# Optimization experiments

Measured on AMD Instinct MI355X. Metric: run time of the kernel, lower is better.

The kernel has to match this reference:

```python
import math
import jax
import jax.numpy as jnp
from jax import lax
import numpy as np

D_MODEL = 1024
BATCH = 2
SEQ = 8192
DEPTH = 2

GRID_W = 64
CTX_LEN = 256
EPS = 1e-6
LB_FLOOR = 1e-30
F32 = jnp.float32
CHUNK = 64
Q_BLOCK = 128

GDN_HEADS = 4
GDN_DK = 128
GDN_DV = 128
GDN_KEY = GDN_HEADS * GDN_DK
GDN_VAL = GDN_HEADS * GDN_DV
CONV_K = 3

MLA_HEADS = 4
MLA_Q_RANK = 384
MLA_KV_RANK = 256
MLA_NOPE = 128
MLA_ROPE = 64
MLA_V = 128
MLA_SCALE = (MLA_NOPE + MLA_ROPE) ** -0.5
ROPE_BASE = 10000.0
ROPE_NF = MLA_ROPE // 4

HG_HEADS = 4
HG_DK = 128
HG_DV = 128
HG_KEY = HG_HEADS * HG_DK
HG_VAL = HG_HEADS * HG_DV

N_BRANCH = 3
BRANCH_W = GDN_VAL
D_FF = 2816
N_MOD = 9

IN_SIZES = (GDN_KEY, GDN_KEY, GDN_VAL, GDN_VAL, 2 * GDN_HEADS, 2 * GDN_HEADS,
            MLA_Q_RANK, MLA_KV_RANK, MLA_ROPE,
            HG_KEY, 2 * HG_KEY, HG_VAL, HG_VAL,
            N_BRANCH * D_MODEL)
IN_COLS = sum(IN_SIZES)


def rms_norm(x, w):
    xf = x.astype(F32)
    y = xf * lax.rsqrt(jnp.mean(xf * xf, axis=-1, keepdims=True) + EPS)
    return (y * w.astype(F32)).astype(x.dtype)


def l2_normalize(x):
    return x * lax.rsqrt(jnp.sum(x * x, axis=-1, keepdims=True) + EPS)


def modulate(h, shift, scale):
    return h * (1 + scale) + shift


def split_heads(t, n_heads):
    b, s, _ = t.shape
    return t.reshape(b, s, n_heads, -1).transpose(0, 2, 1, 3)


def merge_heads(t):
    b, h, s, d = t.shape
    return t.transpose(0, 2, 1, 3).reshape(b, s, h * d)


def swiglu(h, w_i, w_o):
    gate, up = jnp.split(h @ w_i, 2, axis=-1)
    return (jax.nn.silu(gate) * up) @ w_o


def ffn_sublayer(x, mod, pre_w, post_w, w_i, w_o):
    shift, scale, gate = mod
    h = modulate(rms_norm(x, pre_w), shift, scale)
    return x + 0.5 * gate * rms_norm(swiglu(h, w_i, w_o), post_w)


def short_conv(x, w):
    pad = CONV_K // 2
    t = x.shape[1]
    xp = jnp.pad(x, ((0, 0), (pad, pad), (0, 0)))
    return jax.nn.silu(sum(xp[:, j:j + t] * w[j] for j in range(CONV_K)))


def to_chunks(t):
    b, h, n = t.shape[:3]
    t = t.reshape(b, h, n // CHUNK, CHUNK, *t.shape[3:])
    return jnp.moveaxis(t, 2, 0)


def from_chunks(t):
    t = jnp.moveaxis(t, 0, 2)
    return t.reshape(t.shape[0], t.shape[1], -1, *t.shape[4:])


def masked_decay(diff, mask):
    return jnp.where(mask, jnp.exp(jnp.where(mask, diff, 0.0)), 0.0)


def gdn_chunk_scan(s0, q, k, v, g, beta):
    incl = jnp.tril(jnp.ones((CHUNK, CHUNK), bool))
    strict = jnp.tril(jnp.ones((CHUNK, CHUNK), bool), -1)
    eye = jnp.eye(CHUNK, dtype=F32)

    def step(s, inp):
        qc, kc, vc, gc, bc = inp
        gcum = jnp.cumsum(gc, axis=-1)
        dmask = masked_decay(gcum[..., :, None] - gcum[..., None, :], incl)
        kb = kc * bc[..., None]
        a = jnp.where(strict, jnp.einsum('bhid,bhjd->bhij', kb, kc) * dmask, 0.0)
        m = eye + a
        u = lax.linalg.triangular_solve(m, vc * bc[..., None], left_side=True, lower=True, unit_diagonal=True)
        w = lax.linalg.triangular_solve(m, kb * jnp.exp(gcum)[..., None], left_side=True, lower=True, unit_diagonal=True)
        v_new = u - jnp.einsum('bhck,bhkv->bhcv', w, s)
        attn = jnp.einsum('bhid,bhjd->bhij', qc, kc) * dmask
        o = (jnp.einsum('bhck,bhkv->bhcv', qc * jnp.exp(gcum)[..., None], s)
             + jnp.einsum('bhij,bhjv->bhiv', attn, v_new))
        g_last = gcum[..., -1:]
        s = (s * jnp.exp(g_last)[..., None]
             + jnp.einsum('bhck,bhcv->bhkv', kc * jnp.exp(g_last - gcum)[..., None], v_new))
        return s, o

    s, o = lax.scan(step, s0, tuple(to_chunks(t) for t in (q, k, v, g, beta)))
    return from_chunks(o), s


def gla_chunk_scan(s0, q, k, v, g):
    incl = jnp.tril(jnp.ones((CHUNK, CHUNK), bool))[:, :, None]

    def step(s, inp):
        qc, kc, vc, gc = inp
        gcum = jnp.cumsum(gc, axis=-2)
        rel = masked_decay(gcum[..., :, None, :] - gcum[..., None, :, :], incl)
        attn = jnp.einsum('bhik,bhjk,bhijk->bhij', qc, kc, rel)
        o = (jnp.einsum('bhck,bhkv->bhcv', qc * jnp.exp(gcum), s)
             + jnp.einsum('bhij,bhjv->bhiv', attn, vc))
        g_last = gcum[..., -1:, :]
        s = (s * jnp.exp(g_last)[..., 0, :, None]
             + jnp.einsum('bhck,bhcv->bhkv', kc * jnp.exp(g_last - gcum), vc))
        return s, o

    s, o = lax.scan(step, s0, tuple(to_chunks(t) for t in (q, k, v, g)))
    return from_chunks(o), s


def bidirectional_scan(scan_fn, s0, ctx_fwd, lat_fwd, ctx_bwd, lat_bwd):
    flip = lambda t: jnp.flip(t, axis=2)
    oc_f, sc_f = scan_fn(s0, *ctx_fwd)
    ol_f, _ = scan_fn(sc_f, *lat_fwd)
    oc_b, sc_b = scan_fn(s0, *[flip(t) for t in ctx_bwd])
    ol_b, _ = scan_fn(sc_b, *[flip(t) for t in lat_bwd])
    return oc_f + flip(oc_b), ol_f + flip(ol_b)


def gdn_branch(p_ctx, p_lat, conv_w, a_log, dt_bias, norm_w):
    def prep(q, k, v, a, b):
        bsz, t = q.shape[:2]
        qkv = short_conv(jnp.concatenate([q, k, v], axis=-1), conv_w).astype(F32)
        q, k, v = jnp.split(qkv, [GDN_KEY, 2 * GDN_KEY], axis=-1)
        q = l2_normalize(split_heads(q, GDN_HEADS)) * GDN_DK ** -0.5
        k = l2_normalize(split_heads(k, GDN_HEADS))
        v = split_heads(v, GDN_HEADS)
        a = a.astype(F32).reshape(bsz, t, 2, GDN_HEADS)
        b = b.astype(F32).reshape(bsz, t, 2, GDN_HEADS)
        g = -jnp.exp(a_log.astype(F32)) * jax.nn.softplus(a + dt_bias.astype(F32))
        beta = jax.nn.sigmoid(b)
        g = jnp.transpose(g, (2, 0, 3, 1))
        beta = jnp.transpose(beta, (2, 0, 3, 1))
        return (q, k, v, g[0], beta[0]), (q, k, v, g[1], beta[1])

    c_fwd, c_bwd = prep(p_ctx[0], p_ctx[1], p_ctx[2], p_ctx[4], p_ctx[5])
    l_fwd, l_bwd = prep(p_lat[0], p_lat[1], p_lat[2], p_lat[4], p_lat[5])
    s0 = jnp.zeros((p_lat[0].shape[0], GDN_HEADS, GDN_DK, GDN_DV), F32)
    oc, ol = bidirectional_scan(gdn_chunk_scan, s0, c_fwd, l_fwd, c_bwd, l_bwd)

    def readout(o, gate):
        y = rms_norm(o, norm_w) * jax.nn.silu(split_heads(gate, GDN_HEADS).astype(F32))
        return merge_heads(y).astype(gate.dtype)

    return readout(oc, p_ctx[3]), readout(ol, p_lat[3])


def axial_rope_tables(n):
    rows = n // GRID_W
    row = jnp.repeat(jnp.arange(rows, dtype=F32), GRID_W)
    col = jnp.tile(jnp.arange(GRID_W, dtype=F32), rows)
    inv = ROPE_BASE ** (-jnp.arange(ROPE_NF, dtype=F32) / ROPE_NF)
    ang = jnp.stack([row[:, None] * inv, col[:, None] * inv], axis=1)
    return jnp.cos(ang), jnp.sin(ang)


def apply_axial_rope(x, cos, sin):
    xs = x.astype(F32).reshape(*x.shape[:-1], 2, 2, ROPE_NF)
    x1, x2 = xs[..., 0, :], xs[..., 1, :]
    c, s = cos[:, None], sin[:, None]
    out = jnp.stack([x1 * c - x2 * s, x2 * c + x1 * s], axis=-2)
    return out.reshape(x.shape).astype(x.dtype)


def softmax_attention(q, k, v):
    s = jnp.einsum('bqhd,bkhd->bhqk', q, k).astype(F32) * MLA_SCALE
    p = jax.nn.softmax(s, axis=-1).astype(v.dtype)
    o = jnp.einsum('bhqk,bkhd->bqhd', p, v)
    return o.reshape(o.shape[0], o.shape[1], -1)


def mla_branch(p_ctx, p_lat, q_norm_w, kv_norm_w, w_q_b, w_kv_b, cos, sin):
    def qkv(qa, kva, kr, rotate):
        bsz, t = qa.shape[:2]
        q = (rms_norm(qa, q_norm_w) @ w_q_b).reshape(bsz, t, MLA_HEADS, MLA_NOPE + MLA_ROPE)
        kv = (rms_norm(kva, kv_norm_w) @ w_kv_b).reshape(bsz, t, MLA_HEADS, MLA_NOPE + MLA_V)
        q_nope, q_rope = q[..., :MLA_NOPE], q[..., MLA_NOPE:]
        k_nope, v = kv[..., :MLA_NOPE], kv[..., MLA_NOPE:]
        k_rope = kr[:, :, None, :]
        if rotate:
            q_rope = apply_axial_rope(q_rope, cos, sin)
            k_rope = apply_axial_rope(k_rope, cos, sin)
        q = jnp.concatenate([q_nope, q_rope], axis=-1)
        k = jnp.concatenate([k_nope, jnp.broadcast_to(k_rope, (bsz, t, MLA_HEADS, MLA_ROPE))], axis=-1)
        return q, k, v

    qc, kc, vc = qkv(*p_ctx, False)
    ql, kl, vl = qkv(*p_lat, True)
    y_ctx = softmax_attention(qc, kc, vc)
    k_all = jnp.concatenate([kc, kl], axis=1)
    v_all = jnp.concatenate([vc, vl], axis=1)
    bsz, n = ql.shape[:2]
    qb = jnp.moveaxis(ql.reshape(bsz, n // Q_BLOCK, Q_BLOCK, MLA_HEADS, -1), 1, 0)
    ob = lax.map(lambda qblk: softmax_attention(qblk, k_all, v_all), qb)
    y_lat = jnp.moveaxis(ob, 0, 1).reshape(bsz, n, MLA_HEADS * MLA_V)
    return y_ctx, y_lat


def hgrn2_branch(p_ctx, p_lat, lb, norm_w):
    lb = lb.astype(F32)
    log_lb = jnp.log(jnp.maximum(lb, LB_FLOOR))
    log_1m_lb = jnp.log1p(-lb)

    def prep(q, f, i):
        bsz, t = q.shape[:2]
        f = f.astype(F32).reshape(bsz, t, 2, HG_KEY)
        log_f = jnp.logaddexp(log_lb, log_1m_lb + jax.nn.log_sigmoid(f))
        k = (1 - lb) * jax.nn.sigmoid(-f)
        q = split_heads(q.astype(F32), HG_HEADS) * HG_DK ** -0.5
        v = split_heads(i.astype(F32), HG_HEADS)
        return tuple((q, split_heads(k[:, :, d], HG_HEADS), v, split_heads(log_f[:, :, d], HG_HEADS))
                     for d in range(2))

    c_fwd, c_bwd = prep(p_ctx[0], p_ctx[1], p_ctx[2])
    l_fwd, l_bwd = prep(p_lat[0], p_lat[1], p_lat[2])
    s0 = jnp.zeros((p_lat[0].shape[0], HG_HEADS, HG_DK, HG_DV), F32)
    oc, ol = bidirectional_scan(gla_chunk_scan, s0, c_fwd, l_fwd, c_bwd, l_bwd)

    def readout(o, gate):
        y = rms_norm(o, norm_w) * jax.nn.silu(split_heads(gate, HG_HEADS).astype(F32))
        return merge_heads(y).astype(gate.dtype)

    return readout(oc, p_ctx[3]), readout(ol, p_lat[3])

# ... rest of the reference not shown
```

## Files before the change

### kernel.hip

```cpp
#include <hip/hip_runtime.h>
#include <hip/hip_cooperative_groups.h>
#include <cstdint>
#include <cstdio>
namespace cg = cooperative_groups;

typedef unsigned short bf16_t;
typedef short bf16x8 __attribute__((ext_vector_type(8)));
typedef float f32x16 __attribute__((ext_vector_type(16)));
typedef float f32x4 __attribute__((ext_vector_type(4)));
typedef float f32x2 __attribute__((ext_vector_type(2)));
typedef unsigned u32x4 __attribute__((ext_vector_type(4)));
typedef unsigned u32x2 __attribute__((ext_vector_type(2)));
#define DEV __device__ __forceinline__

#ifndef COOP
#define COOP 1
#endif
#ifndef PROBE_SCAN_ONLY
#define PROBE_SCAN_ONLY 0
#endif
#ifndef PROBE_DUP_S
#define PROBE_DUP_S -1
#define PROBE_DUP_S2 -1
#endif
// ... 75 lines not shown
  x += __int_as_float(__builtin_amdgcn_update_dpp(0, __float_as_int(x), 0x4E, 0xf, 0xf, true));
  x += __int_as_float(__builtin_amdgcn_update_dpp(0, __float_as_int(x), 0x141, 0xf, 0xf, true));
  x += __int_as_float(__builtin_amdgcn_update_dpp(0, __float_as_int(x), 0x140, 0xf, 0xf, true));
  return x;
}
DEV int TIDX() { int t = __builtin_amdgcn_workitem_id_x(); asm volatile("" : "+v"(t)); return t; }
DEV int sel_of(int r) { return r < TL ? (r >> 13) : 2; }
DEV int kx_of(int r) { return r < TL ? (r & 8191) : 8192 + ((r - TL) & 255); }
DEV int batch_of(int r) { return r < TL ? (r >> 13) : ((r - TL) >> 8); }
DEV int swz(int row, int ch) { return row * 128 + (((ch ^ (row >> 1)) & 7) << 4); }


DEV int vblock() { const int G = gridDim.x, j = blockIdx.x; return (G & 7) ? j : (j & 7) * (G >> 3) + (j >> 3); }
DEV void tile_map(int idx, int MT, int NT, int& mt, int& nt) {
  const int nig = 8 * NT, g = idx / nig, fm = g * 8, gsz = (MT - fm) < 8 ? (MT - fm) : 8, r = idx - g * nig;
  mt = fm + r % gsz; nt = r / gsz;
}


#define XB_TMO      128
#define XB_XCNT(j)  (256  + 64 * (j))
#define XB_XSUB(j)  (1280 + 64 * (j))
#define XB_XGEN(j)  (2304 + 64 * (j))
#define XB_TOP      3328
#define XB_TOPGEN   3392
#define XCD_BAR_WORDS 3456
#define XB_SPIN_CAP (1u << 22)
#define LAS __attribute__((address_space(3)))
static_assert(XCD_BAR_WORDS * 4 <= BAR_BYTES, "barrier words");
DEV unsigned xb_ld(unsigned* p) { return __hip_atomic_load(p, __ATOMIC_RELAXED, __HIP_MEMORY_SCOPE_AGENT); }
DEV unsigned xb_add(unsigned* p, unsigned v) { return __hip_atomic_fetch_add(p, v, __ATOMIC_RELAXED, __HIP_MEMORY_SCOPE_AGENT); }
DEV unsigned xb_xcc_id() { return (unsigned)__builtin_amdgcn_s_getreg((3 << 11) | 20) & 0xFu; }
#define XB_SPIN(cond, bar) do { unsigned _sp = 0; while (cond) { __builtin_amdgcn_s_sleep(1); \
    if ((++_sp & 255u) == 0u) { if (xb_ld(&(bar)[XB_TMO])) break; if (_sp > XB_SPIN_CAP) { atomicAdd(&(bar)[XB_TMO], 1u); break; } } } } while (0)
struct XcdBarrier { unsigned* bar; unsigned x; volatile LAS unsigned* st; };
DEV XcdBarrier xcd_barrier_post(unsigned* bar, volatile LAS unsigned* st) {
  XcdBarrier b; b.bar = bar; b.x = xb_xcc_id(); b.st = st;
  if (__builtin_amdgcn_workitem_id_x() == 0) (void)xb_add(&bar[XB_XCNT(b.x)], 1u);
  return b;
}
DEV void xcd_barrier_complete(unsigned* bar, unsigned x, unsigned& nloc, unsigned& nx) {
  const unsigned G = gridDim.x;
  unsigned sum, cnt, mine, sp = 0u;
  for (;;) {
    sum = 0u; cnt = 0u; mine = 0u;
#pragma unroll
    for (unsigned j = 0; j < 16; ++j) { const unsigned c = xb_ld(&bar[XB_XCNT(j)]); sum += c; cnt += (c > 0u) ? 1u : 0u; mine = (j == x) ? c : mine; }
    if (sum == G) break;
    __builtin_amdgcn_s_sleep(1);
    if ((++sp & 255u) == 0u) { if (xb_ld(&bar[XB_TMO])) break; if (sp > XB_SPIN_CAP) { atomicAdd(&bar[XB_TMO], 1u); break; } }
  }
  nloc = mine > 0u ? mine : 1u; nx = cnt > 0u ? cnt : 1u;
}
DEV void xcd_barrier(const XcdBarrier& b) {
  asm volatile("s_waitcnt vmcnt(0)" ::: "memory");
  __syncthreads();
  if (__builtin_amdgcn_workitem_id_x() == 0) {
    unsigned* bar = b.bar;
    __builtin_amdgcn_s_waitcnt(0);
    unsigned nloc = b.st[0], nx = b.st[1];
    if (nloc == 0u) { xcd_barrier_complete(bar, b.x, nloc, nx); b.st[0] = nloc; b.st[1] = nx; }
    const unsigned old = xb_add(&bar[XB_XSUB(b.x)], 1u);
    const unsigned gen = old / nloc;
    if (old + 1u == (gen + 1u) * nloc) {
      __builtin_amdgcn_fence(__ATOMIC_RELEASE, "agent");
      asm volatile("s_waitcnt vmcnt(0)" ::: "memory");
      const unsigned og = xb_add(&bar[XB_TOP], 1u);
      const unsigned tg = og / nx;
      if (og + 1u == (tg + 1u) * nx) xb_add(&bar[XB_TOPGEN], 1u);
      else XB_SPIN(xb_ld(&bar[XB_TOPGEN]) == tg, bar);
      __builtin_amdgcn_fence(__ATOMIC_ACQUIRE, "agent");
      xb_add(&bar[XB_XGEN(b.x)], 1u);
      asm volatile("s_waitcnt vmcnt(0)" ::: "memory");
    } else {
      XB_SPIN(xb_ld(&bar[XB_XGEN(b.x)]) == gen, bar);
      __builtin_amdgcn_fence(__ATOMIC_ACQUIRE, "agent");
      asm volatile("s_waitcnt vmcnt(0)" ::: "memory");
    }
  }
  __syncthreads();
}

#if COOP
#define GRID_SYNC() xcd_barrier(xb)
#else
#define GRID_SYNC()
#endif

template <int BN>
DEV void gemm_core_reg(const bf16_t* __restrict__ A, int lda, const bf16_t* __restrict__ B, int ldb, int K, f32x16 (&acc)[2][BN / 64], char* lds) {
  constexpr int NB = BN / 64, NBL = BN / 32;
  constexpr int A_BYTES = 128 * 128, ST = A_BYTES + BN * 128;
  const int tid = TIDX(), lane = tid & 63, wid = tid >> 6, wr = wid >> 1, wc = wid & 1;
  const int lrow = tid >> 3, lch = tid & 7;
  u32x4 ra[2][4], rb[2][NBL];
  const bf16_t* ap = A + (size_t)lrow * lda + lch * 8;
  const bf16_t* bp = B + (size_t)lrow * ldb + lch * 8;
  const int nk = K >> 6;
#define GC_LOAD(set, k0) do { _Pragma("unroll") for (int i = 0; i < 4; ++i) ra[set][i] = *(const u32x4*)(ap + (size_t)(32 * i) * lda + (k0)); \
    _Pragma("unroll") for (int i = 0; i < NBL; ++i) rb[set][i] = *(const u32x4*)(bp + (size_t)(32 * i) * ldb + (k0)); } while (0)
#define GC_STORE(stage, set) do { char* st_ = lds + (stage) * ST; _Pragma("unroll") for (int i = 0; i < 4; ++i) *(u32x4*)(st_ + swz(lrow + 32 * i, lch)) = ra[set][i]; \
    _Pragma("unroll") for (int i = 0; i < NBL; ++i) *(u32x4*)(st_ + A_BYTES + swz(lrow + 32 * i, lch)) = rb[set][i]; } while (0)
#define GC_COMPUTE(stage) do { const char* cur = lds + (stage) * ST; _Pragma("unroll") for (int ks = 0; ks < 4; ++ks) { const int ch = ks * 2 + (lane >> 5); bf16x8 af[2], bfr[NB]; \
    _Pragma("unroll") for (int mi = 0; mi < 2; ++mi) af[mi] = *(const bf16x8*)(cur + swz(wr * 64 + mi * 32 + (lane & 31), ch)); \
    _Pragma("unroll") for (int ni = 0; ni < NB; ++ni) bfr[ni] = *(const bf16x8*)(cur + A_BYTES + swz(wc * (BN / 2) + ni * 32 + (lane & 31), ch)); \
    _Pragma("unroll") for (int mi = 0; mi < 2; ++mi) _Pragma("unroll") for (int ni = 0; ni < NB; ++ni) acc[mi][ni] = __builtin_amdgcn_mfma_f32_32x32x16_bf16(bfr[ni], af[mi], acc[mi][ni], 0, 0, 0); } } while (0)
  GC_LOAD(0, 0);
  GC_STORE(0, 0);
  if (nk > 1) GC_LOAD(1, 64);
  __syncthreads();
  for (int kt = 0; kt < nk; kt += 2) {
    if (kt + 2 < nk) GC_LOAD(0, (kt + 2) * 64);
    __builtin_amdgcn_sched_barrier(0);
    GC_COMPUTE(0);
    __builtin_amdgcn_sched_barrier(0);
    if (kt + 1 < nk) GC_STORE(1, 1);
    __syncthreads();
    if (kt + 1 >= nk) break;
    if (kt + 3 < nk) GC_LOAD(1, (kt + 3) * 64);
    __builtin_amdgcn_sched_barrier(0);
    GC_COMPUTE(1);
    __builtin_amdgcn_sched_barrier(0);
    if (kt + 2 < nk) GC_STORE(0, 0);
    __syncthreads();
  }
#undef GC_LOAD
#undef GC_STORE
#undef GC_COMPUTE
}
#define LDSAS __attribute__((address_space(3)))
template <int N> DEV void wait_vmcnt() { asm volatile("s_waitcnt vmcnt(%0)" ::"n"(N) : "memory"); }
template <int BN>
DEV void gemm_core(const bf16_t* __restrict__ A, int lda, const bf16_t* __restrict__ B, int ldb, int K, f32x16 (&acc)[2][BN / 64], char* lds) {
  constexpr int NB = BN / 64, NPB = BN / 32;
  constexpr int NP = 4 + NPB;
  constexpr int A_BYTES = 128 * 128, ST = A_BYTES + BN * 128;
  const int tid = TIDX(), lane = tid & 63, wid = __builtin_amdgcn_readfirstlane(tid >> 6), wr = wid >> 1, wc = wid & 1;
  LDSAS char* l3 = (LDSAS char*)lds;
  unsigned offA[4], offB[NPB];
#pragma unroll
  for (int i = 0; i < 4; ++i) { const int row = (wid * 4 + i) * 8 + (lane >> 3); offA[i] = (unsigned)(row * lda + (((lane & 7) ^ ((row >> 1) & 7)) << 3)) * 2u; }
#pragma unroll
  for (int i = 0; i < NPB; ++i) { const int row = (wid * NPB + i) * 8 + (lane >> 3); offB[i] = (unsigned)(row * ldb + (((lane & 7) ^ ((row >> 1) & 7)) << 3)) * 2u; }
  const int nk = K >> 6;
#define GD_ISSUE(stage, kt_) do { const char* ga_ = (const char*)A + (size_t)(kt_) * 128; const char* gb_ = (const char*)B + (size_t)(kt_) * 128; \
    _Pragma("unroll") for (int i = 0; i < 4; ++i) __builtin_amdgcn_global_load_lds((const unsigned*)(ga_ + offA[i]), (LDSAS unsigned*)(l3 + (stage) * ST + (wid * 4 + i) * 1024), 16, 0, 0); \
    _Pragma("unroll") for (int i = 0; i < NPB; ++i) __builtin_amdgcn_global_load_lds((const unsigned*)(gb_ + offB[i]), (LDSAS unsigned*)(l3 + (stage) * ST + A_BYTES + (wid * NPB + i) * 1024), 16, 0, 0); } while (0)
  wait_vmcnt<0>();
  GD_ISSUE(0, 0);
  if (nk > 1) { GD_ISSUE(1, 1); wait_vmcnt<NP>(); } else wait_vmcnt<0>();
  __builtin_amdgcn_s_barrier(); asm volatile("" ::: "memory");
  for (int kt = 0; kt < nk; ++kt) {
    const char* cur = lds + (kt & 1) * ST;
    bf16x8 af[2][2], bfr[2][NB];
#define GD_FRAGS(set, ks_) do { const int ch_ = (ks_) * 2 + (lane >> 5); \
      _Pragma("unroll") for (int mi = 0; mi < 2; ++mi) af[set][mi] = *(const bf16x8*)(cur + swz(wr * 64 + mi * 32 + (lane & 31), ch_)); \
      _Pragma("unroll") for (int ni = 0; ni < NB; ++ni) bfr[set][ni] = *(const bf16x8*)(cur + A_BYTES + swz(wc * (BN / 2) + ni * 32 + (lane & 31), ch_)); } while (0)
#define GD_MMA(set) do { _Pragma("unroll") for (int mi = 0; mi < 2; ++mi) _Pragma("unroll") for (int ni = 0; ni < NB; ++ni) \
      acc[mi][ni] = __builtin_amdgcn_mfma_f32_32x32x16_bf16(bfr[set][ni], af[set][mi], acc[mi][ni], 0, 0, 0); } while (0)
    GD_FRAGS(0, 0);
    __builtin_amdgcn_sched_barrier(0);
    GD_FRAGS(1, 1);
    __builtin_amdgcn_sched_barrier(0);
    GD_MMA(0);
    __builtin_amdgcn_sched_barrier(0);
    GD_FRAGS(0, 2);
    __builtin_amdgcn_sched_barrier(0);
    GD_MMA(1);
    __builtin_amdgcn_sched_barrier(0);
    GD_FRAGS(1, 3);
    __builtin_amdgcn_sched_barrier(0);
    GD_MMA(0);
    __builtin_amdgcn_sched_barrier(0);
    GD_MMA(1);
#undef GD_FRAGS
#undef GD_MMA
    asm volatile("s_waitcnt lgkmcnt(0)" ::: "memory");
    __builtin_amdgcn_s_barrier(); asm volatile("" ::: "memory");
    if (kt + 2 < nk) { GD_ISSUE(kt & 1, kt + 2); wait_vmcnt<NP>(); }
    else wait_vmcnt<0>();
    __builtin_amdgcn_s_barrier(); asm volatile("" ::: "memory");
  }
#undef GD_ISSUE
}
template <int NB>
DEV void zero_acc(f32x16 (&acc)[2][NB]) {
#pragma unroll
  for (int a = 0; a < 2; ++a)
#pragma unroll
    for (int b = 0; b < NB; ++b)
#pragma unroll
      for (int i = 0; i < 16; ++i) acc[a][b][i] = 0.f;
}

struct Cv { const float* src; int ld; int K; int Np; int kind; const float* ks; bf16_t* dst; };
DEV int cv_map(int kind, int n) {
  if (kind == 0) return n;
  if (kind == 1) { const int g = n >> 6, r = n & 63; return r < 32 ? g * 32 + r : 2816 + g * 32 + (r - 32); }
  if (kind == 2) {
    if (n < 2064) return n;
    if (n < 2176) return -1;
    if (n < 2880) return 2064 + (n - 2176);
    if (n < 2944) return -1;
    return 2768 + (n - 2944);
  }
  return 5328 + n;
}
DEV void cv_run(const Cv c, char* lds) {
  float* tile = (float*)lds;
  const int tid = TIDX();
  const int nkt = c.K >> 6, ntile = nkt * (c.Np >> 6);
  for (int t = blockIdx.x; t < ntile; t += gridDim.x) {
    const int k0 = (t % nkt) * 64, n0 = (t / nkt) * 64;
    const int nn = tid & 63, src_n = cv_map(c.kind, n0 + nn);
#pragma unroll 4
    for (int i = 0; i < 16; ++i) {
      const int k = i * 4 + (tid >> 6);
      float v = 0.f;
      if (src_n >= 0) { v = c.src[(size_t)(k0 + k) * c.ld + src_n]; if (c.ks) v *= c.ks[k0 + k]; }
      tile[k * 65 + nn] = v;
    }
    __syncthreads();
#pragma unroll 4
    for (int i = 0; i < 16; ++i) {
      const int n = i * 4 + (tid >> 6), k = tid & 63;
      c.dst[(size_t)(n0 + n) * c.K + k0 + k] = f2bf(tile[k * 65 + n]);
    }
    __syncthreads();
  }
}
DEV void conv_ffn(const P& p, int l, int f, char* lds) {
  bf16_t* wt = (bf16_t*)(p.ws + OFF_WT);
  Cv a = {p.ffn_w_in + (size_t)(l * 2 + f) * 1024 * 5632, 5632, 1024, 5632, 1, nullptr, (bf16_t*)((char*)wt + WT_WI)};
  cv_run(a, lds);
  Cv b = {p.ffn_w_out + (size_t)(l * 2 + f) * 2816 * 1024, 1024, 2816, 1024, 0, nullptr, (bf16_t*)((char*)wt + WT_WO)};
  cv_run(b, lds);
}
DEV void conv_mixer(const P& p, int l, char* lds) {
  char* wt = p.ws + OFF_WT;
  const float* win = p.w_in + (size_t)l * 1024 * WIN_LD;
  Cv a = {win, WIN_LD, 1024, NWIN, 2, nullptr, (bf16_t*)(wt + WT_WIN)}; cv_run(a, lds);
  Cv b = {win, WIN_LD, 1024, 3072, 3, nullptr, (bf16_t*)(wt + WT_WG)}; cv_run(b, lds);
  Cv c = {p.mla_w_q_b + (size_t)l * 384 * 768, 768, 384, 768, 0, p.mla_q_norm + l * 384, (bf16_t*)(wt + WT_WQB)}; cv_run(c, lds);
  Cv d = {p.mla_w_kv_b + (size_t)l * 256 * 1024, 1024, 256, 1024, 0, p.mla_kv_norm + l * 256, (bf16_t*)(wt + WT_WKVB)}; cv_run(d, lds);
#pragma unroll 1
  for (int j = 0; j < 3; ++j) {
    Cv e = {p.w_branch + (size_t)(l * 3 + j) * 512 * 1024, 1024, 512, 1024, 0, nullptr, (bf16_t*)(wt + WT_WBR) + (size_t)j * 1024 * 512};
    cv_run(e, lds);
  }
  Cv f = {p.w_out + (size_t)l * 1024 * 1024, 1024, 1024, 1024, 0, nullptr, (bf16_t*)(wt + WT_WOUT)}; cv_run(f, lds);
}

DEV void phase0(const P& p, char* lds) {
  const int tid = TIDX();
  {
    const f32x4* s = (const f32x4*)p.x; f32x4* d = (f32x4*)p.out;
    const size_t n = (size_t)TL * D / 4;
    for (size_t i = (size_t)blockIdx.x * 256 + tid; i < n; i += (size_t)gridDim.x * 256) d[i] = s[i];
    const f32x4* s2 = (const f32x4*)p.ctx; f32x4* d2 = (f32x4*)(p.ws + OFF_HCTX);
    const size_t n2 = 512ull * D / 4;
    for (size_t i = (size_t)blockIdx.x * 256 + tid; i < n2; i += (size_t)gridDim.x * 256) d2[i] = s2[i];
  }
  {
    float* sv = (float*)lds;
    float* modp = (float*)(p.ws + OFF_MODP);
    for (int t = blockIdx.x; t < 2 * 36 * 4; t += gridDim.x) {
      const int ks = t & 3, cb = (t >> 2) % 36, l = t / 144;
      __syncthreads();
      {
        const int k = ks * 256 + tid;
        sv[tid] = siluf_(p.c[k]); sv[256 + tid] = siluf_(p.c[1024 + k]); sv[512 + tid] = siluf_(p.c_ctx[k]);
      }
      __syncthreads();
      const int col = cb * 256 + tid;
      const float* w = p.w_ada + ((size_t)l * 1024 + ks * 256) * 9216 + col;
      float a0 = 0.f, a1 = 0.f, a2 = 0.f;
#pragma unroll 8
      for (int k = 0; k < 256; ++k) { const float wv = w[(size_t)k * 9216]; a0 += sv[k] * wv; a1 += sv[256 + k] * wv; a2 += sv[512 + k] * wv; }
      float* o = modp + ((size_t)(ks * 2 + l) * 3) * 9216 + col;
      o[0] = a0; o[9216] = a1; o[2 * 9216] = a2;
    }
    __syncthreads();
  }
  conv_ffn(p, 0, 0, lds);
}
DEV void phase0b(const P& p) {
  const float* modp = (const float*)(p.ws + OFF_MODP);
  float* mod = (float*)(p.ws + OFF_MOD);
  for (int i = blockIdx.x * 256 + TIDX(); i < 2 * 3 * 9216; i += gridDim.x * 256) {
    const int col = i % 9216, l = i / (3 * 9216);
    float v = p.b_ada[l * 9216 + col];
#pragma unroll
    for (int ks = 0; ks < 4; ++ks) v += modp[(size_t)ks * 2 * 3 * 9216 + i];
    mod[i] = v;
  }
}

DEV void row_phase(const P& p, bool do_post, int l_post, const bf16_t* __restrict__ Y, int gate_idx, float gate_mul, int postw_idx,
                   bool do_pre, int l_pre, int prew_idx, int shift_idx, bf16_t* __restrict__ Aout, int nrows = T) {
  const float* mod = (const float*)(p.ws + OFF_MOD);
  float* hctx = (float*)(p.ws + OFF_HCTX);
  const int lane = TIDX() & 63, wid = TIDX() >> 6;
  for (int r = blockIdx.x * 4 + wid; r < nrows; r += gridDim.x * 4) {
    float* hrow = r < TL ? p.out + (size_t)r * D : hctx + (size_t)(r - TL) * D;
    const int sel = sel_of(r);
    f32x4 h[4];
#pragma unroll
    for (int i = 0; i < 4; ++i) h[i] = *(const f32x4*)(hrow + i * 256 + lane * 4);
    if (do_post) {
      f32x4 y[4]; float ss = 0.f;
#pragma unroll
      for (int i = 0; i < 4; ++i) { const u32x2 yw = *(const u32x2*)(Y + (size_t)r * D + i * 256 + lane * 4); y[i] = (f32x4){bflo(yw[0]), bfhi(yw[0]), bflo(yw[1]), bfhi(yw[1])}; ss += y[i][0] * y[i][0] + y[i][1] * y[i][1] + y[i][2] * y[i][2] + y[i][3] * y[i][3]; }
      ss = wave_sum(ss);
      const float rs = rsqrtf(ss * (1.f / 1024.f) + EPS);
      const float* pw = p.norm_w + (size_t)(l_post * 6 + postw_idx) * 1024;
      const float* gt = mod + ((size_t)(l_post * 3 + sel) * 9 + gate_idx) * 1024;
#pragma unroll
      for (int i = 0; i < 4; ++i) {
        const f32x4 w4 = *(const f32x4*)(pw + i * 256 + lane * 4), g4 = *(const f32x4*)(gt + i * 256 + lane * 4);
        h[i] += gate_mul * g4 * (y[i] * rs * w4);
        *(f32x4*)(hrow + i * 256 + lane * 4) = h[i];
      }
    }
    if (do_pre) {
      float ss = 0.f;
#pragma unroll
      for (int i = 0; i < 4; ++i) ss += h[i][0] * h[i][0] + h[i][1] * h[i][1] + h[i][2] * h[i][2] + h[i][3] * h[i][3];
      ss = wave_sum(ss);
      const float rs = rsqrtf(ss * (1.f / 1024.f) + EPS);
// ... 399 lines not shown
  float m = -1e30f, lsum = 0.f;
  char* Kl = lds;
  char* Vl = lds + 64 * 384;
  const int pi = (l31 & 19) | ((l31 & 4) << 1) | ((l31 & 8) >> 1);
  const bf16_t* vbase = MVT + (size_t)(b * 4 + h) * 128 * KSP;
  for (int kt = 0; kt < nkt; ++kt) {
    const int kx0 = kx_begin + kt * 64;
    const int rb = kx0 < 8192 ? b * 8192 + kx0 : TL + b * 256 + (kx0 - 8192);
    u32x4 kr[6], vr[4];
#pragma unroll
    for (int i = 0; i < 6; ++i) {
      const int c = tid + 256 * i, row = c / 24, ch = c % 24;
      kr[i] = ch < 16 ? *(const u32x4*)(MKN + (size_t)(rb + row) * 512 + h * 128 + ch * 8) : *(const u32x4*)(MKR + (size_t)(rb + row) * 64 + (ch - 16) * 8);
    }
#pragma unroll
    for (int i = 0; i < 4; ++i) {
      const int c = tid + 256 * i, row = c >> 3, ch = c & 7;
      vr[i] = *(const u32x4*)(vbase + (size_t)row * KSP + kx0 + ch * 8);
    }
    __syncthreads();
#pragma unroll
    for (int i = 0; i < 6; ++i) {
      const int c = tid + 256 * i, row = c / 24, ch = c % 24;
      *(u32x4*)(Kl + row * 384 + (((ch & 24) | ((ch ^ (row >> 1)) & 7)) << 4)) = kr[i];
    }
#pragma unroll
    for (int i = 0; i < 4; ++i) {
      const int c = tid + 256 * i, row = c >> 3, ch = c & 7;
      *(u32x4*)(Vl + swz(row, ch)) = vr[i];
    }
    __syncthreads();
    f32x16 sacc[2];
#pragma unroll
    for (int i = 0; i < 16; ++i) { sacc[0][i] = 0.f; sacc[1][i] = 0.f; }
#pragma unroll
    for (int s = 0; s < 12; ++s) {
      const int ch = s * 2 + h2;
#pragma unroll
      for (int kb = 0; kb < 2; ++kb) {
        const int row = kb * 32 + pi;
        const bf16x8 kf = *(const bf16x8*)(Kl + row * 384 + (((ch & 24) | ((ch ^ (row >> 1)) & 7)) << 4));
        sacc[kb] = __builtin_amdgcn_mfma_f32_32x32x16_bf16(kf, qf[s], sacc[kb], 0, 0, 0);
      }
      if (s & 1) __builtin_amdgcn_sched_barrier(0);
    }
    float mx = sacc[0][0];
#pragma unroll
    for (int i = 1; i < 16; ++i) mx = fmaxf(mx, sacc[0][i]);
#pragma unroll
    for (int i = 0; i < 16; ++i) mx = fmaxf(mx, sacc[1][i]);
    mx = fmaxf(mx, __shfl_xor(mx, 32));
    const float mn = fmaxf(m, mx);
    const float alpha = __builtin_amdgcn_exp2f(m - mn);
    m = mn;
    float ps = 0.f;
#pragma unroll
    for (int kb = 0; kb < 2; ++kb)
#pragma unroll
      for (int i = 0; i < 16; ++i) { const float e = __builtin_amdgcn_exp2f(sacc[kb][i] - mn); sacc[kb][i] = e; ps += e; }
    lsum = lsum * alpha + ps;
#pragma unroll
    for (int d = 0; d < 4; ++d) oacc[d] = oacc[d] * alpha;
    bf16x8 pf[4];
#pragma unroll
    for (int kb = 0; kb < 2; ++kb)
#pragma unroll
      for (int s2 = 0; s2 < 2; ++s2) {
        u32x4 pw = {pk2(sacc[kb][8 * s2 + 0], sacc[kb][8 * s2 + 1]), pk2(sacc[kb][8 * s2 + 2], sacc[kb][8 * s2 + 3]),
                    pk2(sacc[kb][8 * s2 + 4], sacc[kb][8 * s2 + 5]), pk2(sacc[kb][8 * s2 + 6], sacc[kb][8 * s2 + 7])};
        pf[kb * 2 + s2] = __builtin_bit_cast(bf16x8, pw);
      }
    __builtin_amdgcn_sched_barrier(0);
#pragma unroll
    for (int s = 0; s < 4; ++s) {
#pragma unroll
      for (int d = 0; d < 4; ++d) {
        const bf16x8 vf = *(const bf16x8*)(Vl + swz(d * 32 + l31, s * 2 + h2));
        oacc[d] = __builtin_amdgcn_mfma_f32_32x32x16_bf16(vf, pf[s], oacc[d], 0, 0, 0);
      }
      __builtin_amdgcn_sched_barrier(0);
    }
  }
  lsum += __shfl_xor(lsum, 32);
  const float inv = 1.f / lsum;
  bf16_t* dst = YB + (size_t)qrow * 512 + h * 128 + 4 * h2;
#pragma unroll
  for (int d = 0; d < 4; ++d)
#pragma unroll
    for (int q = 0; q < 4; ++q) st4bf(dst + d * 32 + 8 * q, oacc[d][q * 4] * inv, oacc[d][q * 4 + 1] * inv, oacc[d][q * 4 + 2] * inv, oacc[d][q * 4 + 3] * inv);
  __syncthreads();
}

DEV void mixer_item(const P& p, int it, char* lds) {
  if (it < 256) {
    const int br = it >> 7, rem = it & 127, cgp = rem & 7, dir = (rem >> 3) & 1, h = (rem >> 4) & 3, b = rem >> 6;
    if (br == 0) scan_task<0>(p, b, h, dir, cgp, lds); else scan_task<1>(p, b, h, dir, cgp, lds);
  } else {
    const int a = it - 256;
    if (a < 512) { const int qt = a & 63, h = (a >> 6) & 3, b = a >> 8; attn_task(p, b, h, b * 8192 + qt * 128, 0, 132, lds); }
    else { const int c = a - 512, qt = c & 1, h = (c >> 1) & 3, b = c >> 3; attn_task(p, b, h, TL + b * 256 + qt * 128, 8192, 4, lds); }
  }
}
DEV void mixer_phase(const P& p, int l, char* lds) {
  __shared__ int sh_task;
  unsigned* ctr = (unsigned*)(p.ws + OFF_BAR) + 3600 + l * 64;
  const int G = gridDim.x;
  for (int it = blockIdx.x; it < 256; it += G) mixer_item(p, it, lds);
  for (;;) {
    __syncthreads();
    if (TIDX() == 0) sh_task = (int)atomicAdd(ctr, 1u);
    __syncthreads();
    const int a = sh_task;
    if (a >= 528) break;
    mixer_item(p, 256 + a, lds);
  }
}

DEV void readout_phase(const P& p, int l) {
  char* U = p.ws + OFF_U;
  const bf16_t *OGF = (const bf16_t*)(U + U_OGF), *OGB = (const bf16_t*)(U + U_OGB), *OHF = (const bf16_t*)(U + U_OHF), *OHB = (const bf16_t*)(U + U_OHB);
  const bf16_t *GG = (const bf16_t*)(U + U_GG), *HG = (const bf16_t*)(U + U_HG);
  bf16_t *YA = (bf16_t*)(U + U_YA), *YC = (bf16_t*)(U + U_YC);
  const int lane = TIDX() & 63, wid = TIDX() >> 6;
  for (int r = blockIdx.x * 4 + wid; r < T; r += gridDim.x * 4) {
#pragma unroll
    for (int br = 0; br < 2; ++br) {
      const bf16_t* of = br ? OHF : OGF; const bf16_t* ob = br ? OHB : OGB; const bf16_t* gt = br ? HG : GG;
      const float* nw = (br ? p.hg_norm : p.gdn_norm) + l * 128 + (lane & 15) * 8;
      const size_t off = (size_t)r * 512 + lane * 8;
      const u32x4 a = *(const u32x4*)(of + off), b2 = *(const u32x4*)(ob + off), g = *(const u32x4*)(gt + off);
      float o[8]; float ss = 0.f;
#pragma unroll
      for (int i = 0; i < 4; ++i) { o[2 * i] = bflo(a[i]) + bflo(b2[i]); o[2 * i + 1] = bfhi(a[i]) + bfhi(b2[i]); }
#pragma unroll
      for (int i = 0; i < 8; ++i) ss += o[i] * o[i];
      ss = sum16(ss);
      const float rs = rsqrtf(ss * (1.f / 128.f) + EPS);
      float y[8];
#pragma unroll
      for (int i = 0; i < 8; ++i) { const float gv = (i & 1) ? bfhi(g[i >> 1]) : bflo(g[i >> 1]); y[i] = o[i] * rs * nw[i] * siluf_(gv); }
      u32x4 w = {pk2(y[0], y[1]), pk2(y[2], y[3]), pk2(y[4], y[5]), pk2(y[6], y[7])};
      *(u32x4*)((br ? YC : YA) + off) = w;
    }
  }
}

DEV void merge_gemm(const P& p, char* lds, int MT) {
  char* U = p.ws + OFF_U;
  const bf16_t* ARE = (const bf16_t*)(U + U_ARE);
  const bf16_t* WG = (const bf16_t*)(p.ws + OFF_WT + WT_WG);
  const bf16_t* WBR = (const bf16_t*)(p.ws + OFF_WT + WT_WBR);
  bf16_t* M = (bf16_t*)(U + U_M);
  const int lane = TIDX() & 63, wid = TIDX() >> 6, wr = wid >> 1, wc = wid & 1, h2 = lane >> 5;
  constexpr int NT = 1024 / 64;
  for (int t = vblock(); t < MT * NT; t += gridDim.x) {
    int mt, nt; tile_map(t, MT, NT, mt, nt);
    f32x16 macc[2][1]; zero_acc<1>(macc);
#pragma unroll 1
    for (int j = 0; j < 3; ++j) {
      const bf16_t* Yj = j == 0 ? (const bf16_t*)(U + U_YA) : (j == 1 ? (const bf16_t*)(p.ws + OFF_A) : (const bf16_t*)(U + U_YC));
      f32x16 ag[2][1]; zero_acc<1>(ag);
      gemm_core<64>(ARE + (size_t)mt * 128 * 1024, 1024, WG + ((size_t)j * 1024 + nt * 64) * 1024, 1024, 1024, ag, lds);
      f32x16 ab[2][1]; zero_acc<1>(ab);
      gemm_core<64>(Yj + (size_t)mt * 128 * 512, 512, WBR + ((size_t)j * 1024 + nt * 64) * 512, 512, 512, ab, lds);
#pragma unroll
      for (int mi = 0; mi < 2; ++mi)
#pragma unroll
        for (int i = 0; i < 16; ++i) macc[mi][0][i] += sigmoidf_(ag[mi][0][i]) * ab[mi][0][i];
    }
#pragma unroll
    for (int mi = 0; mi < 2; ++mi) {
      const int row = mt * 128 + wr * 64 + mi * 32 + (lane & 31);
      bf16_t* dst = M + (size_t)row * D + nt * 64 + wc * 32 + 4 * h2;
#pragma unroll
      for (int q = 0; q < 4; ++q) st4bf(dst + 8 * q, macc[mi][0][q * 4], macc[mi][0][q * 4 + 1], macc[mi][0][q * 4 + 2], macc[mi][0][q * 4 + 3]);
    }
  }
}

DEV void run_phase(const P& p, int ph, char* lds) {
  char* U = p.ws + OFF_U;
  bf16_t* Abuf = (bf16_t*)(p.ws + OFF_A);
  bf16_t* Y = (bf16_t*)(U + U_Y);
  if (ph == 0) { phase0(p, lds); return; }
  if (ph == 1) { phase0b(p); return; }
  if (ph == 2) { row_phase(p, false, 0, nullptr, 0, 0.f, 0, true, 0, 0, 0, Abuf); return; }
  const int l = (ph - 3) / 13, s = (ph - 3) % 13;
  const int MTall = T / 128, MTpost = (l == 1) ? TL / 128 : T / 128, rows_post = (l == 1) ? TL : T;
  switch (s) {
    case 0: ffn_gemm1(p, lds, MTall); break;
    case 1: gemm_f32out((const bf16_t*)(U + U_HFF), DFF, (const bf16_t*)(p.ws + OFF_WT + WT_WO), Y, lds, MTall); break;
    case 2: row_phase(p, true, l, Y, 2, 0.5f, 1, true, l, 2, 3, Abuf); conv_mixer(p, l, lds); break;
    case 3: win_gemm(p, l, lds); break;
    case 4: gdn_prep_rows(p, l); mla_prep_gemms(p, lds); break;
    case 5: mixer_phase(p, l, lds); break;
    case 6: readout_phase(p, l); row_phase(p, false, 0, nullptr, 0, 0.f, 0, true, l, 2, 3, (bf16_t*)(U + U_ARE)); break;
    case 7: merge_gemm(p, lds, MTpost); break;
    case 8: gemm_f32out((const bf16_t*)(U + U_M), 1024, (const bf16_t*)(p.ws + OFF_WT + WT_WOUT), Y, lds, MTpost); break;
    case 9: row_phase(p, true, l, Y, 5, 1.0f, 3, true, l, 4, 6, Abuf, rows_post); conv_ffn(p, l, 1, lds); break;
    case 10: ffn_gemm1(p, lds, MTpost); break;
    case 11: gemm_f32out((const bf16_t*)(U + U_HFF), DFF, (const bf16_t*)(p.ws + OFF_WT + WT_WO), Y, lds, MTpost); break;
    case 12:
      if (l == 0) { row_phase(p, true, 0, Y, 8, 0.5f, 5, true, 1, 0, 0, Abuf); conv_ffn(p, 1, 0, lds); }
      else row_phase(p, true, 1, Y, 8, 0.5f, 5, false, 0, 0, 0, Abuf, TL);
      break;
    default: break;
  }
}
constexpr int NPHASE = 3 + 2 * 13;

template <int PH>
DEV void run_all(const P& p, char* lds, const XcdBarrier& xb) {
  run_phase(p, PH, lds);
  if constexpr (PROBE_SCAN_ONLY != 0 && PH >= 3 && (PH - 3) % 13 == 5) { GRID_SYNC(); if (PROBE_SCAN_ONLY == 1) { if (blockIdx.x < 256) mixer_item(p, blockIdx.x, lds); } else { for (int a = (int)blockIdx.x - 256; a >= 0 && a < 528; a += gridDim.x - 256) mixer_item(p, 256 + a, lds); } }
  if constexpr (PROBE_DUP_S >= 0 && PH >= 3 && ((PH - 3) % 13 == PROBE_DUP_S || (PH - 3) % 13 == PROBE_DUP_S2)) { GRID_SYNC(); run_phase(p, PH, lds); }
  if constexpr (PH + 1 < NPHASE) { GRID_SYNC(); run_all<PH + 1>(p, lds, xb); }
}
#if COOP
__global__ void __launch_bounds__(256, 2) mega(P p) {
  __shared__ __attribute__((aligned(16))) char lds[65536];
  __shared__ uint4 xb_words;
  if (__builtin_amdgcn_workitem_id_x() == 0) xb_words = make_uint4(0u, 0u, 0u, 0u);
  __syncthreads();
  XcdBarrier xb = xcd_barrier_post((unsigned*)(p.ws + OFF_BAR), (volatile LAS unsigned*)&xb_words);
  if (p.ws == nullptr) cg::this_grid().sync();
  run_all<0>(p, lds, xb);
}
#else
template <int PH>
__global__ void __launch_bounds__(256, 2) mega(P p) {
  __shared__ __attribute__((aligned(16))) char lds[65536];
  run_phase(p, PH, lds);
}
template <int PH> void launch_all(const P& p, int grid, hipStream_t stream) {
  hipLaunchKernelGGL(mega<PH>, dim3(grid), dim3(256), 0, stream, p);
  if constexpr (PH + 1 < NPHASE) launch_all<PH + 1>(p, grid, stream);
}
#endif

extern "C" void kernel_launch(void* const* d_in, const int* in_sizes, int n_in, void* d_out, int out_size, void* d_ws, size_t ws_size, hipStream_t stream) {
  if (ws_size < WS_NEED) { fprintf(stderr, "workspace too small: %zu < %zu\n", ws_size, (size_t)WS_NEED); return; }
  P p{};
  const float** pp = (const float**)&p;
  for (int i = 0; i < 22; ++i) pp[i] = (const float*)d_in[i];
  p.out = (float*)d_out; p.ws = (char*)d_ws;
  static int grid_blocks = 0;
  if (!grid_blocks) {
    int dev = 0, cus = 0, per_cu = 0;
    (void)hipGetDevice(&dev);
    (void)hipDeviceGetAttribute(&cus, hipDeviceAttributeMultiprocessorCount, dev);
#if COOP
    (void)hipOccupancyMaxActiveBlocksPerMultiprocessor(&per_cu, mega, 256, 0);
#else
    per_cu = 2;
#endif
    if (per_cu > 2) per_cu = 2;
    if (per_cu < 1) per_cu = 1;
    grid_blocks = cus * per_cu;
  }
#if COOP
  (void)hipMemsetAsync((char*)d_ws + OFF_BAR, 0, BAR_BYTES, stream);
  void* args[] = {&p};
  hipError_t e = hipLaunchCooperativeKernel((void*)mega, dim3(grid_blocks), dim3(256), args, 0, stream);
  if (e != hipSuccess) fprintf(stderr, "cooperative launch failed: %s (grid %d)\n", hipGetErrorString(e), grid_blocks);
#else
  launch_all<0>(p, grid_blocks, stream);
#endif
}
```

Measured before the change: 7.035 ms.

## Widen merge GEMM tiles to 128 columns and simplify gemm_core inner loop

The merge-branch GEMM now computes 128-column output tiles instead of 64, so each A-tile load (the modulated input and the branch outputs) is reused across twice as many columns and fewer tiles are scheduled. The sigmoid gate is applied in place right after the gate GEMM, which shortens the lifetime of the extra accumulators. Separately, the gemm_core inner loop drops the hand-scheduled double-buffered fragment loads and sched_barriers for a plain unrolled loop over k-steps, leaving instruction ordering to the compiler. The wider tiles raise register pressure and halve the number of work tiles, which can reduce parallelism, and the simpler loop may lose overlap between LDS reads and MFMAs in every GEMM that uses this core.

Result: no change. 6.978 ms (-0.8%).

```diff
diff --git a/kernel.hip b/kernel.hip
--- a/kernel.hip
+++ b/kernel.hip
@@ -251,29 +251,19 @@
   __builtin_amdgcn_s_barrier(); asm volatile("" ::: "memory");
   for (int kt = 0; kt < nk; ++kt) {
     const char* cur = lds + (kt & 1) * ST;
-    bf16x8 af[2][2], bfr[2][NB];
-#define GD_FRAGS(set, ks_) do { const int ch_ = (ks_) * 2 + (lane >> 5); \
-      _Pragma("unroll") for (int mi = 0; mi < 2; ++mi) af[set][mi] = *(const bf16x8*)(cur + swz(wr * 64 + mi * 32 + (lane & 31), ch_)); \
-      _Pragma("unroll") for (int ni = 0; ni < NB; ++ni) bfr[set][ni] = *(const bf16x8*)(cur + A_BYTES + swz(wc * (BN / 2) + ni * 32 + (lane & 31), ch_)); } while (0)
-#define GD_MMA(set) do { _Pragma("unroll") for (int mi = 0; mi < 2; ++mi) _Pragma("unroll") for (int ni = 0; ni < NB; ++ni) \
-      acc[mi][ni] = __builtin_amdgcn_mfma_f32_32x32x16_bf16(bfr[set][ni], af[set][mi], acc[mi][ni], 0, 0, 0); } while (0)
-    GD_FRAGS(0, 0);
-    __builtin_amdgcn_sched_barrier(0);
-    GD_FRAGS(1, 1);
-    __builtin_amdgcn_sched_barrier(0);
-    GD_MMA(0);
-    __builtin_amdgcn_sched_barrier(0);
-    GD_FRAGS(0, 2);
-    __builtin_amdgcn_sched_barrier(0);
-    GD_MMA(1);
-    __builtin_amdgcn_sched_barrier(0);
-    GD_FRAGS(1, 3);
-    __builtin_amdgcn_sched_barrier(0);
-    GD_MMA(0);
-    __builtin_amdgcn_sched_barrier(0);
-    GD_MMA(1);
-#undef GD_FRAGS
-#undef GD_MMA
+#pragma unroll
+    for (int ks = 0; ks < 4; ++ks) {
+      const int ch = ks * 2 + (lane >> 5);
+      bf16x8 af[2], bfr[NB];
+#pragma unroll
+      for (int mi = 0; mi < 2; ++mi) af[mi] = *(const bf16x8*)(cur + swz(wr * 64 + mi * 32 + (lane & 31), ch));
+#pragma unroll
+      for (int ni = 0; ni < NB; ++ni) bfr[ni] = *(const bf16x8*)(cur + A_BYTES + swz(wc * (BN / 2) + ni * 32 + (lane & 31), ch));
+#pragma unroll
+      for (int mi = 0; mi < 2; ++mi)
+#pragma unroll
+        for (int ni = 0; ni < NB; ++ni) acc[mi][ni] = __builtin_amdgcn_mfma_f32_32x32x16_bf16(bfr[ni], af[mi], acc[mi][ni], 0, 0, 0);
+    }
     asm volatile("s_waitcnt lgkmcnt(0)" ::: "memory");
     __builtin_amdgcn_s_barrier(); asm volatile("" ::: "memory");
     if (kt + 2 < nk) { GD_ISSUE(kt & 1, kt + 2); wait_vmcnt<NP>(); }
@@ -979,28 +969,39 @@
   const bf16_t* WBR = (const bf16_t*)(p.ws + OFF_WT + WT_WBR);
   bf16_t* M = (bf16_t*)(U + U_M);
   const int lane = TIDX() & 63, wid = TIDX() >> 6, wr = wid >> 1, wc = wid & 1, h2 = lane >> 5;
-  constexpr int NT = 1024 / 64;
+  constexpr int NT = 1024 / 128;
   for (int t = vblock(); t < MT * NT; t += gridDim.x) {
     int mt, nt; tile_map(t, MT, NT, mt, nt);
-    f32x16 macc[2][1]; zero_acc<1>(macc);
+    f32x16 macc[2][2]; zero_acc<2>(macc);
 #pragma unroll 1
     for (int j = 0; j < 3; ++j) {
       const bf16_t* Yj = j == 0 ? (const bf16_t*)(U + U_YA) : (j == 1 ? (const bf16_t*)(p.ws + OFF_A) : (const bf16_t*)(U + U_YC));
-      f32x16 ag[2][1]; zero_acc<1>(ag);
-      gemm_core<64>(ARE + (size_t)mt * 128 * 1024, 1024, WG + ((size_t)j * 1024 + nt * 64) * 1024, 1024, 1024, ag, lds);
-      f32x16 ab[2][1]; zero_acc<1>(ab);
-      gemm_core<64>(Yj + (size_t)mt * 128 * 512, 512, WBR + ((size_t)j * 1024 + nt * 64) * 512, 512, 512, ab, lds);
+      f32x16 ag[2][2]; zero_acc<2>(ag);
+      gemm_core<128>(ARE + (size_t)mt * 128 * 1024, 1024, WG + ((size_t)j * 1024 + nt * 128) * 1024, 1024, 1024, ag, lds);
 #pragma unroll
       for (int mi = 0; mi < 2; ++mi)
 #pragma unroll
-        for (int i = 0; i < 16; ++i) macc[mi][0][i] += sigmoidf_(ag[mi][0][i]) * ab[mi][0][i];
+        for (int ni = 0; ni < 2; ++ni)
+#pragma unroll
+          for (int i = 0; i < 16; ++i) ag[mi][ni][i] = sigmoidf_(ag[mi][ni][i]);
+      f32x16 ab[2][2]; zero_acc<2>(ab);
+      gemm_core<128>(Yj + (size_t)mt * 128 * 512, 512, WBR + ((size_t)j * 1024 + nt * 128) * 512, 512, 512, ab, lds);
+#pragma unroll
+      for (int mi = 0; mi < 2; ++mi)
+#pragma unroll
+        for (int ni = 0; ni < 2; ++ni)
+#pragma unroll
+          for (int i = 0; i < 16; ++i) macc[mi][ni][i] += ag[mi][ni][i] * ab[mi][ni][i];
     }
 #pragma unroll
     for (int mi = 0; mi < 2; ++mi) {
       const int row = mt * 128 + wr * 64 + mi * 32 + (lane & 31);
-      bf16_t* dst = M + (size_t)row * D + nt * 64 + wc * 32 + 4 * h2;
-#pragma unroll
-      for (int q = 0; q < 4; ++q) st4bf(dst + 8 * q, macc[mi][0][q * 4], macc[mi][0][q * 4 + 1], macc[mi][0][q * 4 + 2], macc[mi][0][q * 4 + 3]);
+#pragma unroll
+      for (int ni = 0; ni < 2; ++ni) {
+        bf16_t* dst = M + (size_t)row * D + nt * 128 + wc * 64 + ni * 32 + 4 * h2;
+#pragma unroll
+        for (int q = 0; q < 4; ++q) st4bf(dst + 8 * q, macc[mi][ni][q * 4], macc[mi][ni][q * 4 + 1], macc[mi][ni][q * 4 + 2], macc[mi][ni][q * 4 + 3]);
+      }
     }
   }
 }
```
